# Performance work log

Measured on AMD Instinct MI355X. Metric: run time of the kernel, lower is better.

Reference implementation:

```python
import math
import jax
import jax.numpy as jnp
from jax import lax
import numpy as np

D_MODEL = 1024
BATCH = 8
SEQ = 4096
DEPTH = 4

CHUNK = 64
Q_BLOCK = 128
N_MEM = 256
MAX_STREAM_OFFSET = 4096
LN_EPS = 1e-5
RMS_EPS = 1e-6

DA_HEAD_DIM = 64
DA_V_DIM = 2 * DA_HEAD_DIM
DA_WIDTH = D_MODEL // 2
DA_HEADS = DA_WIDTH // DA_V_DIM
DA_QK = 2 * DA_HEADS * DA_HEAD_DIM
ROPE_THETA = 10000.0

RW_HEAD_DIM = 64
RW_WIDTH = D_MODEL // 4
RW_HEADS = RW_WIDTH // RW_HEAD_DIM
RW_DECAY_RANK = 32
RW_AAA_RANK = 32
RW_GATE_RANK = 64
RW_IN = 3 * RW_WIDTH + RW_DECAY_RANK + RW_AAA_RANK + RW_GATE_RANK
RW_SPLITS = tuple(int(v) for v in np.cumsum([RW_WIDTH, RW_WIDTH, RW_WIDTH, RW_DECAY_RANK, RW_AAA_RANK]))
RW_DECAY_SCALE = math.exp(-0.5)
RW_LNX_EPS = 64e-5

S5_WIDTH = D_MODEL - DA_WIDTH - RW_WIDTH
S5_GROUP_CH = 16
S5_GROUPS = S5_WIDTH // S5_GROUP_CH
S5_STATE = 64

MIX_WIDTH = DA_WIDTH + RW_WIDTH + S5_WIDTH
IN_SIZES = (DA_QK, DA_QK, DA_WIDTH, RW_IN, S5_WIDTH)
IN_WIDTH = sum(IN_SIZES)
IN_SPLITS = tuple(int(v) for v in np.cumsum(IN_SIZES)[:-1])

MEM_HEADS = 4
MEM_HEAD_DIM = D_MODEL // MEM_HEADS

D_FF = ((8 * D_MODEL // 3 + 127) // 128) * 128
FFN_CONV = 3

ALPHA = (2.0 * DEPTH) ** 0.25
BETA = (8.0 * DEPTH) ** -0.25


def layer_norm(x, g, b):
    x32 = x.astype(jnp.float32)
    mu = jnp.mean(x32, axis=-1, keepdims=True)
    var = jnp.mean(jnp.square(x32 - mu), axis=-1, keepdims=True)
    return ((x32 - mu) * lax.rsqrt(var + LN_EPS) * g + b).astype(x.dtype)


def rms_norm(x, g):
    x32 = x.astype(jnp.float32)
    y = x32 * lax.rsqrt(jnp.mean(jnp.square(x32), axis=-1, keepdims=True) + RMS_EPS)
    return (y * g).astype(x.dtype)


def rope_tables(positions):
    inv_freq = ROPE_THETA ** (-jnp.arange(0, DA_HEAD_DIM, 2, dtype=jnp.float32) / DA_HEAD_DIM)
    ang = positions.astype(jnp.float32)[..., None] * inv_freq
    ang = jnp.concatenate([ang, ang], axis=-1)
    return jnp.cos(ang), jnp.sin(ang)


def apply_rope(t, cos, sin):
    c = cos[:, :, None, None, :].astype(t.dtype)
    s = sin[:, :, None, None, :].astype(t.dtype)
    half = t.shape[-1] // 2
    rot = jnp.concatenate([-t[..., half:], t[..., :half]], axis=-1)
    return t * c + rot * s


def diff_attention(pq, pk, pv, cos, sin, lam_q1, lam_k1, lam_q2, lam_k2, subln_g, lambda_init):
    bsz, seq, _ = pq.shape
    nb = seq // Q_BLOCK
    q = apply_rope(pq.reshape(bsz, seq, DA_HEADS, 2, DA_HEAD_DIM), cos, sin) * (DA_HEAD_DIM ** -0.5)
    k = apply_rope(pk.reshape(bsz, seq, DA_HEADS, 2, DA_HEAD_DIM), cos, sin)
    q = q.transpose(3, 0, 2, 1, 4)
    k = k.transpose(3, 0, 2, 1, 4)
    v = pv.reshape(bsz, seq, DA_HEADS, DA_V_DIM).transpose(0, 2, 1, 3)
    lam = (jnp.exp(jnp.sum((lam_q1 * lam_k1).astype(jnp.float32)))
           - jnp.exp(jnp.sum((lam_q2 * lam_k2).astype(jnp.float32))) + lambda_init)
    q_blocks = q.reshape(2, bsz, DA_HEADS, nb, Q_BLOCK, DA_HEAD_DIM).transpose(3, 0, 1, 2, 4, 5)
    key_chunk = jnp.arange(seq) // CHUNK

    def block(args):
        i, qb = args
        q_chunk = (i * Q_BLOCK + jnp.arange(Q_BLOCK)) // CHUNK
        mask = key_chunk[None, :] <= q_chunk[:, None]
        s = jnp.einsum('nbhqd,nbhkd->nbhqk', qb, k).astype(jnp.float32)
        p = jax.nn.softmax(jnp.where(mask, s, -jnp.inf), axis=-1)
        attn = p[0] - lam * p[1]
        return jnp.einsum('bhqk,bhkv->bhqv', attn.astype(v.dtype), v)

    o = lax.map(block, (jnp.arange(nb), q_blocks))
    o = o.transpose(1, 2, 0, 3, 4).reshape(bsz, DA_HEADS, seq, DA_V_DIM)
    o = rms_norm(o, subln_g) * (1.0 - lambda_init)
    return o.transpose(0, 2, 1, 3).reshape(bsz, seq, DA_WIDTH)


def rwkv7_time_mix(p, mu, w0, w2, a0, a2, g2, k_k, k_a, r_k, lnx_g, lnx_b):
    bsz, seq, _ = p.shape
    prev = jnp.pad(p, ((0, 0), (1, 0), (0, 0)))[:, :-1]
    p = p + (prev - p) * mu
    r, k, v, wd, ad, gd = jnp.split(p, RW_SPLITS, axis=-1)

    def heads(t):
        return t.astype(jnp.float32).reshape(bsz, seq, RW_HEADS, RW_HEAD_DIM)

    decay = jnp.exp(-RW_DECAY_SCALE * jax.nn.sigmoid((w0 + jnp.tanh(wd) @ w2).astype(jnp.float32)))
    a = jax.nn.sigmoid((a0 + ad @ a2).astype(jnp.float32))
    g = jax.nn.sigmoid(gd) @ g2
    kk = heads(k * k_k)
    kk = kk * lax.rsqrt(jnp.maximum(jnp.sum(kk * kk, axis=-1, keepdims=True), 1e-24))
    k = k.astype(jnp.float32) * (1.0 + (a - 1.0) * k_a)
    r_h, k_h, v_h, w_h, a_h = heads(r), heads(k), heads(v), heads(decay), heads(a)

    def step(state, inp):
        r_t, w_t, k_t, v_t, kk_t, a_t = inp
        sa = jnp.einsum('bhvk,bhk->bhv', state, -kk_t)
        state = (state * w_t[:, :, None, :] + sa[..., None] * (kk_t * a_t)[:, :, None, :]
                 + v_t[..., None] * k_t[:, :, None, :])
        return state, jnp.einsum('bhvk,bhk->bhv', state, r_t)

    xs = tuple(jnp.moveaxis(t, 1, 0) for t in (r_h, w_h, k_h, v_h, kk, a_h))
    s0 = jnp.zeros((bsz, RW_HEADS, RW_HEAD_DIM, RW_HEAD_DIM), jnp.float32)
    _, y = lax.scan(step, s0, xs)
    y = jnp.moveaxis(y, 0, 1)
    mean = jnp.mean(y, axis=-1, keepdims=True)
    var = jnp.mean(jnp.square(y - mean), axis=-1, keepdims=True)
    y = ((y - mean) * lax.rsqrt(var + RW_LNX_EPS)).reshape(bsz, seq, RW_WIDTH) * lnx_g + lnx_b
    bonus = jnp.sum(r_h * k_h * r_k, axis=-1, keepdims=True) * v_h
    y = y + bonus.reshape(bsz, seq, RW_WIDTH)
    return (y * g).astype(p.dtype)


def s5_ssm(u, a_re, a_im, b_re, b_im, c_re, c_im, d_skip, log_step, glu_w, glu_b, out_g):
    bsz, seq, _ = u.shape
    u32 = u.astype(jnp.float32).reshape(bsz, seq, S5_GROUPS, S5_GROUP_CH)
    A = lax.complex(a_re.astype(jnp.float32), a_im.astype(jnp.float32))
    delta = jnp.exp(log_step.astype(jnp.float32))[:, None]
    a_bar = jnp.exp(delta * A)
    Bc = lax.complex(b_re.astype(jnp.float32), b_im.astype(jnp.float32))
    b_bar = ((a_bar - 1.0) / A)[..., None] * Bc
    bu = lax.complex(jnp.einsum('gph,blgh->blgp', jnp.real(b_bar), u32),
                     jnp.einsum('gph,blgh->blgp', jnp.imag(b_bar), u32))
    a_seq = jnp.broadcast_to(a_bar, bu.shape)

    def combine(e1, e2):
        a1, b1 = e1
        a2, b2 = e2
        return a1 * a2, a2 * b1 + b2

    _, states = lax.associative_scan(combine, (a_seq, bu), axis=1)
    Cc = lax.complex(c_re.astype(jnp.float32), c_im.astype(jnp.float32))
    y = jnp.real(jnp.einsum('ghp,blgp->blgh', Cc, states))
    y = (y + d_skip.astype(jnp.float32).reshape(S5_GROUPS, S5_GROUP_CH) * u32).reshape(bsz, seq, S5_WIDTH)
    z = jax.nn.gelu(y)
    z = z * jax.nn.sigmoid(z @ glu_w.astype(jnp.float32) + glu_b)
    return rms_norm(z, out_g).astype(u.dtype)


def memory_cross_attention(x, mem, wq, wkv, wo):
    bsz, seq, _ = x.shape
    q = (x @ wq).reshape(bsz, seq, MEM_HEADS, MEM_HEAD_DIM)
    k, v = jnp.split(mem @ wkv, 2, axis=-1)
    k = k.reshape(bsz, N_MEM, MEM_HEADS, MEM_HEAD_DIM)
    v = v.reshape(bsz, N_MEM, MEM_HEADS, MEM_HEAD_DIM)
    s = jnp.einsum('blhd,bmhd->bhlm', q, k).astype(jnp.float32) * (MEM_HEAD_DIM ** -0.5)
    p = jax.nn.softmax(s, axis=-1).astype(v.dtype)
    o = jnp.einsum('bhlm,bmhd->blhd', p, v).reshape(bsz, seq, D_MODEL)
    return o @ wo


def conv_ffn(x, w_up, conv_w, conv_b, w_down):
    seq = x.shape[1]
    a, g = jnp.split(x @ w_up, 2, axis=-1)
    ap = jnp.pad(a, ((0, 0), (FFN_CONV - 1, 0), (0, 0)))
    a = conv_b + sum(conv_w[j] * ap[:, j:j + seq] for j in range(FFN_CONV))
    return (jax.nn.silu(a) * g) @ w_down


def setup_inputs(seed: int = 0) -> dict:
    key = jax.random.key(seed)
    keys = iter(jax.random.split(key, 64))

    def normal(shape, scale):
        return scale * jax.random.normal(next(keys), shape, jnp.float32)

    def uniform(shape, lo, hi):
        return jax.random.uniform(next(keys), shape, jnp.float32, lo, hi)

    L = DEPTH
    n_idx = jnp.arange(S5_STATE, dtype=jnp.float32)
    positions = (jax.random.randint(next(keys), (BATCH, 1), 0, MAX_STREAM_OFFSET, dtype=jnp.int32)
                 + jnp.arange(SEQ, dtype=jnp.int32)[None, :])
    return {
        'x': normal((BATCH, SEQ, D_MODEL), 1.0),
        'mem': normal((BATCH, N_MEM, D_MODEL), 1.0),
        'positions': positions,
        'w_in': normal((L, D_MODEL, IN_WIDTH), D_MODEL ** -0.5),
        'da_lam_q1': normal((L, DA_HEAD_DIM), 0.1),
        'da_lam_k1': normal((L, DA_HEAD_DIM), 0.1),
        'da_lam_q2': normal((L, DA_HEAD_DIM), 0.1),
        'da_lam_k2': normal((L, DA_HEAD_DIM), 0.1),
        'da_subln_g': 1.0 + normal((L, DA_V_DIM), 0.02),
        'rw_mu': uniform((L, RW_IN), 0.0, 1.0),
        'rw_w0': normal((L, RW_WIDTH), 1.0),
        'rw_w2': normal((L, RW_DECAY_RANK, RW_WIDTH), 0.1 * RW_DECAY_RANK ** -0.5),
        'rw_a0': normal((L, RW_WIDTH), 0.1),
        'rw_a2': normal((L, RW_AAA_RANK, RW_WIDTH), 0.1 * RW_AAA_RANK ** -0.5),
        'rw_g2': normal((L, RW_GATE_RANK, RW_WIDTH), RW_GATE_RANK ** -0.5),
        'rw_k_k': 0.85 + normal((L, RW_WIDTH), 0.02),
        'rw_k_a': 1.0 + normal((L, RW_WIDTH), 0.02),
        'rw_r_k': normal((L, RW_HEADS, RW_HEAD_DIM), 0.1),
        'rw_lnx_g': 1.0 + normal((L, RW_WIDTH), 0.02),
        'rw_lnx_b': normal((L, RW_WIDTH), 0.02),
        's5_a_re': -0.5 + normal((L, S5_GROUPS, S5_STATE), 0.01),
        's5_a_im': math.pi * n_idx + normal((L, S5_GROUPS, S5_STATE), 0.01),
        's5_b_re': normal((L, S5_GROUPS, S5_STATE, S5_GROUP_CH), (2.0 * S5_GROUP_CH) ** -0.5),
        's5_b_im': normal((L, S5_GROUPS, S5_STATE, S5_GROUP_CH), (2.0 * S5_GROUP_CH) ** -0.5),
# ... rest of the reference not shown
```

## Files before the change

### kernel.hip

```cpp
#include <hip/hip_runtime.h>
#include <hip/hip_bf16.h>
#include <hip/hip_cooperative_groups.h>
#include <cstdio>
#include <cstring>
#include <cmath>
#include <cstddef>
namespace cg = cooperative_groups;

#ifndef PROBE_DUP
#define PROBE_DUP 0
#endif
#ifndef MULTI_LAUNCH
#define MULTI_LAUNCH 0
#endif

typedef unsigned short u16;
using bf16x8 = __attribute__((ext_vector_type(8))) short;
using f32x4 = __attribute__((ext_vector_type(4))) float;
using u32x4 = __attribute__((ext_vector_type(4))) unsigned;
#define DI __device__ __forceinline__

constexpr int NTOK = 32768, DM = 1024, SEQ = 4096, NBATCH = 8, DEPTH = 4;
constexpr int INW = 2688, DFF = 2816;
constexpr float ALPHA = 1.681792830507429f;
constexpr float LOG2E = 1.4426950408889634f;

enum { I_X = 0, I_MEM, I_POS, I_WIN, I_LQ1, I_LK1, I_LQ2, I_LK2, I_SUBLN, I_MU, I_W0, I_W2, I_A0, I_A2, I_G2, I_KK, I_KA, I_RK,
       I_LNXG, I_LNXB, I_SARE, I_SAIM, I_SBRE, I_SBIM, I_SCRE, I_SCIM, I_SD, I_SLOG, I_GLUW, I_GLUB, I_SOUTG, I_WOUT, I_LN1G, I_LN1B,
       I_WQ, I_WKV, I_WO, I_LN2G, I_LN2B, I_WUP, I_CONVW, I_CONVB, I_WDOWN, I_LN3G, I_LN3B, N_IN };

constexpr size_t MiB = 1024 * 1024;
constexpr size_t OFF_XB = 0;
constexpr size_t OFF_Y = 0, OFF_G = 32 * MiB, OFF_Z = 48 * MiB;
constexpr size_t OFF_WT = 64 * MiB;
constexpr size_t WT_IN = 0, WT_OUT = WT_IN + 2816ul * 1024 * 2, WT_Q = WT_OUT + 2 * MiB, WT_KV = WT_Q + 2 * MiB, WT_O = WT_KV + 4 * MiB,
                 WT_UP = WT_O + 2 * MiB, WT_DOWN = WT_UP + 11 * MiB, WT_GLU = WT_DOWN + 2816ul * 1024 * 2,
                 WT_W2T = WT_GLU + 131072, WT_A2T = WT_W2T + 16384, WT_G2T = WT_A2T + 16384;
constexpr size_t OFF_KMEM = 97 * MiB;
constexpr size_t OFF_VMEMT = 101 * MiB;
constexpr size_t OFF_MEMB = 105 * MiB;
constexpr size_t OFF_ROPE = 109 * MiB;
constexpr size_t OFF_CNT = 117 * MiB;
constexpr size_t OFF_BONUS = 118 * MiB;
constexpr size_t OFF_DR = 120 * MiB;
constexpr size_t OFF_QK = OFF_DR;
constexpr size_t OFF_RW = OFF_DR + 64 * MiB;
constexpr size_t OFF_S5 = OFF_DR + 120 * MiB;
constexpr size_t OFF_VT = OFF_DR + 136 * MiB;
constexpr size_t OFF_HCAT = OFF_DR + 168 * MiB;
constexpr size_t OFF_REC = OFF_DR + 232 * MiB;
constexpr size_t OFF_QC = OFF_DR;
constexpr size_t OFF_OC = OFF_DR + 64 * MiB;
constexpr size_t OFF_AG = OFF_DR;
constexpr size_t OFF_AF = OFF_DR + 200 * MiB;
constexpr size_t OFF_GF = OFF_AF + 3 * MiB;
constexpr size_t OFF_AL = OFF_GF + 3 * MiB;

struct Params {
  const void* in[48];
  float* xs;
  char* ws;
  float lam_init[4];
  int pad[4];
};

typedef const char __attribute__((address_space(4)))* kaptr_t;
struct PRef {
  struct In { kaptr_t ka; DI const void* operator[](int i) const { return *(const void* const __attribute__((address_space(4)))*)(ka + i * 8); } } in;
  struct Xs { kaptr_t ka; DI operator float*() const { return *(float* const __attribute__((address_space(4)))*)(ka + 384); } } xs;
  struct Ws { kaptr_t ka; DI operator char*() const { return *(char* const __attribute__((address_space(4)))*)(ka + 392); } } ws;
  struct Lam { kaptr_t ka; DI float operator[](int i) const { return *(const float __attribute__((address_space(4)))*)(ka + 400 + i * 4); } } lam_init;
  DI explicit PRef(kaptr_t k) : in{k}, xs{k}, ws{k}, lam_init{k} {}
};
static_assert(offsetof(Params, xs) == 384 && offsetof(Params, ws) == 392 && offsetof(Params, lam_init) == 400, "layout");

DI int ltid() { int t = threadIdx.x; asm volatile("" : "+v"(t)); return t; }
typedef __bf16 bf16v2 __attribute__((ext_vector_type(2)));
typedef float f32v2 __attribute__((ext_vector_type(2)));
DI unsigned pack2(float a, float b) { f32v2 v = {a, b}; return __builtin_bit_cast(unsigned, __builtin_convertvector(v, bf16v2)); }
DI u16 f2bf(float x) { return (u16)(pack2(x, 0.f) & 0xffffu); }
DI float bf2f(u16 h) { return __uint_as_float(((unsigned)h) << 16); }
DI float sigmoidf_(float x) { return 1.f / (1.f + __expf(-x)); }
DI float wave_sum(float v) {
  for (int o = 32; o > 0; o >>= 1) v += __shfl_xor(v, o);
  return v;
}
template <int CTRL> DI float dpp_f(float x) {
  return __int_as_float(__builtin_amdgcn_mov_dpp(__float_as_int(x), CTRL, 0xF, 0xF, true));
}
DI float row16_sum(float x) {
  x += dpp_f<0xB1>(x);
  x += dpp_f<0x4E>(x);
  x += dpp_f<0x141>(x);
  x += dpp_f<0x140>(x);
  return x;
}

constexpr int BM = 256, BK = 64, HALF = 128, HT = HALF * BK;

DI int lds_byte(int r, int c) {
  int st = (r >> 4) * 2 + (c >> 5), rr = r & 15, cc = c & 31, ob = rr * 64 + cc * 2;
  return st * 1024 + (ob ^ (((ob >> 9) & 1) << 5));
}
DI void stage_rc(int b, int& R, int& C) {
  int st = b / 1024, sb = b % 1024, swz = sb ^ (((sb >> 9) & 1) << 5);
  R = (st >> 1) * 16 + swz / 64; C = (st & 1) * 32 + (swz % 64) / 2;
}

struct TileDesc { const u16* A; const u16* B; int brow, bcol, sub; };
template <class TileFn, class Epi>
DI void gemm_stream(int ntiles, int lda, int ldb, int K, TileFn tile_fn, Epi epi) {
  extern __shared__ __attribute__((aligned(16))) u16 shm[];
  if (ntiles <= 0) return;
#define SA(b, h) (shm + ((b) * 2 + (h)) * HT)
#define SB(b, h) (shm + (4 + (b) * 2 + (h)) * HT)
#define STAGE(P, PTR, V, S64, HH, KREL) do { \
    const char* _p = (PTR) + ((KREL) * 128 + (size_t)(2 * (HH)) * (S64)); asm volatile("" : "+s"(_p)); \
    __builtin_amdgcn_global_load_lds((const unsigned*)(_p + (size_t)(V)), (unsigned*)((char*)(P) + tid * 16), 16, 0, 0); \
    const char* _q = (PTR) + ((KREL) * 128 + (size_t)(2 * (HH) + 1) * (S64)); asm volatile("" : "+s"(_q)); \
    __builtin_amdgcn_global_load_lds((const unsigned*)(_q + (size_t)(V)), (unsigned*)((char*)(P) + tid * 16 + 8192), 16, 0, 0); } while (0)
#define LDA(dst, b, h) for (int m = 0; m < 4; ++m) for (int k = 0; k < 2; ++k) \
    dst[m][k] = *reinterpret_cast<const bf16x8*>((char*)SA(b, h) + lds_byte(wr * 64 + m * 16 + fr, k * 32 + fq * 8))
#define LDB(dst, b, h) for (int n = 0; n < 2; ++n) for (int k = 0; k < 2; ++k) \
    dst[n][k] = *reinterpret_cast<const bf16x8*>((char*)SB(b, h) + lds_byte(wc * 32 + n * 16 + fr, k * 32 + fq * 8))
#define MMA(ai, bj, At_, Bt_) do { __builtin_amdgcn_s_setprio(1); \
    for (int m = 0; m < 4; ++m) for (int n = 0; n < 2; ++n) for (int k = 0; k < 2; ++k) \
      acc[ai][bj][m][n] = __builtin_amdgcn_mfma_f32_16x16x32_bf16(Bt_[n][k], At_[m][k], acc[ai][bj][m][n], 0, 0, 0); \
    __builtin_amdgcn_s_setprio(0); } while (0)
#define WAIT_V(n) asm volatile("s_waitcnt vmcnt(" #n ")" ::: "memory")
#define WAIT_L(n) asm volatile("s_waitcnt lgkmcnt(" #n ")" ::: "memory")
#define BAR __builtin_amdgcn_s_barrier()
#define SCHED __builtin_amdgcn_sched_barrier(0)
#define SA0(P_, K) STAGE(SA(0, 0), P_, vA, sA64, 0, K)
#define SA0H(P_, K) STAGE(SA(0, 1), P_, vA, sA64, 1, K)
#define SA1(P_, K) STAGE(SA(1, 0), P_, vA, sA64, 0, K)
#define SA1H(P_, K) STAGE(SA(1, 1), P_, vA, sA64, 1, K)
#define SB0(P_, K) STAGE(SB(0, 0), P_, vB, sB64, 0, K)
#define SB0H(P_, K) STAGE(SB(0, 1), P_, vB, sB64, 1, K)
#define SB1(P_, K) STAGE(SB(1, 0), P_, vB, sB64, 0, K)
#define SB1H(P_, K) STAGE(SB(1, 1), P_, vB, sB64, 1, K)

  const int tid = ltid();
  const int wid = tid >> 6, lane = tid & 63, wr = wid >> 2, wc = wid & 3, fr = lane & 15, fq = lane >> 4;
  unsigned vA, vB;
  { int r0, c0; stage_rc(tid * 16, r0, c0); vA = (unsigned)(r0 * lda + c0) * 2u; vB = (unsigned)(r0 * ldb + c0) * 2u; }
  const unsigned sA64 = (unsigned)lda * 128u, sB64 = (unsigned)ldb * 128u;
  const int nt = K / BK;
  TileDesc cur = tile_fn(0);
  const char* pA = (const char*)(cur.A + (long)cur.brow * lda);
  const char* pB = (const char*)(cur.B + (long)cur.bcol * ldb);
  SB0(pB, 0); SA0(pA, 0); SB0H(pB, 0); SA0H(pA, 0);
  if (wr == 1) BAR;
  WAIT_V(4); BAR;
  SB1(pB, 1); SA1(pA, 1); SB1H(pB, 1);
  WAIT_V(6); BAR;
  for (int ti = 0; ti < ntiles; ++ti) {
    const TileDesc nxt = tile_fn(ti + 1 < ntiles ? ti + 1 : ti);
    const char* pAn = (const char*)(nxt.A + (long)nxt.brow * lda);
    const char* pBn = (const char*)(nxt.B + (long)nxt.bcol * ldb);
    f32x4 acc[2][2][4][2];
    for (int a = 0; a < 2; ++a) for (int b = 0; b < 2; ++b) for (int m = 0; m < 4; ++m) for (int n = 0; n < 2; ++n) acc[a][b][m][n] = f32x4{0.f, 0.f, 0.f, 0.f};
    bf16x8 At[4][2], B0[2][2], B1[2][2];
    for (int t = 0; t < nt; t += 2) {
      const bool last = (t == nt - 2);
      const char* pA2 = last ? pAn - 256 : pA;
      const char* pB2 = last ? pBn - 256 : pB;
      LDB(B0, 0, 0); SCHED; LDA(At, 0, 0); SA1H(pA, 1);
      WAIT_L(8); BAR; WAIT_L(0); MMA(0, 0, At, B0); BAR; SCHED;
      LDB(B1, 0, 1); SB0(pB2, 2);
      BAR; WAIT_L(0); MMA(0, 1, At, B1); BAR;
      LDA(At, 0, 1); SA0(pA2, 2);
      BAR; WAIT_L(0); MMA(1, 0, At, B0); BAR; SCHED;
      SB0H(pB2, 2);
      WAIT_V(6); BAR; MMA(1, 1, At, B1); BAR;
      LDB(B0, 1, 0); SCHED; LDA(At, 1, 0); SA0H(pA2, 2);
      WAIT_L(8); BAR; WAIT_L(0); MMA(0, 0, At, B0); BAR; SCHED;
      LDB(B1, 1, 1); SB1(pB2, 3);
      BAR; WAIT_L(0); MMA(0, 1, At, B1); BAR;
      LDA(At, 1, 1); SA1(pA2, 3);
      BAR; WAIT_L(0); MMA(1, 0, At, B0); BAR; SCHED;
      SB1H(pB2, 3);
      WAIT_V(6); BAR; MMA(1, 1, At, B1); BAR;
      pA += 256; pB += 256;
    }
    if (wr == 0) BAR;
    if (epi.kind == 10) {
      const PRef pe(epi.ka);
      up_epilogue(pe, epi.lay, acc, cur.brow, cur.bcol, wr, wc, fr, fq, reinterpret_cast<float*>(reinterpret_cast<char*>(shm) + 131072));
    } else {
#pragma unroll
      for (int ai = 0; ai < 2; ++ai)
#pragma unroll
        for (int bj = 0; bj < 2; ++bj)
#pragma unroll
          for (int m = 0; m < 4; ++m)
#pragma unroll
            for (int n = 0; n < 2; ++n)
              epi(cur.sub, cur.brow + ai * HALF + wr * 64 + m * 16 + fr, cur.bcol + bj * HALF + wc * 32 + n * 16 + fq * 4, acc[ai][bj][m][n]);
    }
    WAIT_V(0);
    cur = nxt; pA = pAn; pB = pBn;
    if (wr == 1 && ti + 1 < ntiles) BAR;
  }
  __syncthreads();
#undef SA
#undef SB
}

template <int CTRL> DI float dppz(float x) {
  return __int_as_float(__builtin_amdgcn_update_dpp(0, __float_as_int(x), CTRL, 0xF, 0xF, true));
}
DI void up_epilogue(const PRef& p, int l, const f32x4 (&acc)[2][2][4][2], int brow, int bcol, int wr, int wc, int fr, int fq, float* exch) {
  char* ws = p.ws;
  u16* hmid = (u16*)(ws + OFF_AG);
  const int pm = brow >> 8, pn = bcol >> 8;
  const int cw0 = pn * 128 + wc * 32 + fq * 4;
  const float* cwp = (const float*)p.in[I_CONVW] + (size_t)l * 3 * DFF;
  const float* cbp = (const float*)p.in[I_CONVB] + (size_t)l * DFF;
#pragma unroll
  for (int ai = 0; ai < 2; ++ai)
#pragma unroll
    for (int n = 0; n < 2; ++n) {
      if (fr >= 14) {
        const f32x4 v = acc[ai][0][3][n];
        *reinterpret_cast<float4*>(exch + (((ai * 2 + wr) * 2 + (fr - 14)) * 128 + wc * 32 + n * 16 + fq * 4)) = make_float4(v[0], v[1], v[2], v[3]);
        if (ai == 1 && wr == 1)
          *reinterpret_cast<float4*>((float*)(ws + OFF_AL) + ((size_t)(pm * 2 + (fr - 14)) * DFF + cw0 + n * 16)) = make_float4(v[0], v[1], v[2], v[3]);
      }
      if (ai == 0 && wr == 0 && fr < 2) {
        const f32x4 va = acc[0][0][0][n], vg = acc[0][1][0][n];
        *reinterpret_cast<float4*>((float*)(ws + OFF_AF) + ((size_t)(pm * 2 + fr) * DFF + cw0 + n * 16)) = make_float4(va[0], va[1], va[2], va[3]);
        *reinterpret_cast<float4*>((float*)(ws + OFF_GF) + ((size_t)(pm * 2 + fr) * DFF + cw0 + n * 16)) = make_float4(vg[0], vg[1], vg[2], vg[3]);
      }
    }
  __syncthreads();
#pragma unroll
  for (int ai = 0; ai < 2; ++ai) {
    const int sp = ai * 2 + wr;
#pragma unroll
    for (int n = 0; n < 2; ++n) {
      const int c = cw0 + n * 16;
      const float4 w0 = *reinterpret_cast<const float4*>(cwp + c), w1 = *reinterpret_cast<const float4*>(cwp + DFF + c);
      const float4 w2 = *reinterpret_cast<const float4*>(cwp + 2 * DFF + c), bs = *reinterpret_cast<const float4*>(cbp + c);
      float4 p62 = make_float4(0.f, 0.f, 0.f, 0.f), p63 = p62;
      if (sp > 0) {
        p62 = *reinterpret_cast<const float4*>(exch + (((sp - 1) * 2 + 0) * 128 + wc * 32 + n * 16 + fq * 4));
        p63 = *reinterpret_cast<const float4*>(exch + (((sp - 1) * 2 + 1) * 128 + wc * 32 + n * 16 + fq * 4));
      }
      const float w0a[4] = {w0.x, w0.y, w0.z, w0.w}, w1a[4] = {w1.x, w1.y, w1.z, w1.w}, w2a[4] = {w2.x, w2.y, w2.z, w2.w}, bsa[4] = {bs.x, bs.y, bs.z, bs.w};
      const float p62a[4] = {p62.x, p62.y, p62.z, p62.w}, p63a[4] = {p63.x, p63.y, p63.z, p63.w};
#pragma unroll
      for (int m = 0; m < 4; ++m) {
        float o[4];
#pragma unroll
        for (int j = 0; j < 4; ++j) {
          const float a = acc[ai][0][m][n][j], g = acc[ai][1][m][n][j];
          float pr1 = dppz<0x111>(a), pr2 = dppz<0x112>(a);
          if (m == 0) {
            if (fr == 0) { pr1 = p63a[j]; pr2 = p62a[j]; }
            if (fr == 1) { pr2 = p63a[j]; }
          } else {
            const float am = acc[ai][0][m - 1][n][j];
            const float mir = dppz<0x140>(am);
            const float swp = dppz<0xB1>(mir);
            if (fr == 0) { pr1 = mir; }
            if (fr < 2) { pr2 = swp; }
          }
          const float cv = bsa[j] + w0a[j] * pr2 + w1a[j] * pr1 + w2a[j] * a;
          o[j] = cv * sigmoidf_(cv) * g;
        }
        uint2 ov; ov.x = pack2(o[0], o[1]); ov.y = pack2(o[2], o[3]);
        *reinterpret_cast<uint2*>(hmid + (size_t)(brow + ai * HALF + wr * 64 + m * 16 + fr) * DFF + c) = ov;
      }
    }
  }
  __syncthreads();
}

struct EpiGen {
  int kind, lay; kaptr_t ka;
  DI void operator()(int sub, int row, int col, f32x4 v) const {
    const PRef p(ka);
    if (kind == 4 || kind == 8 || kind == 12) {
      float* X = p.xs;
      float4* q = reinterpret_cast<float4*>(X + (size_t)row * DM + col);
      const float4* qi = (kind == 4 && lay == 0) ? reinterpret_cast<const float4*>((const float*)p.in[I_X] + (size_t)row * DM + col) : q;
      float4 x = *qi;
      x.x = ALPHA * x.x + v[0]; x.y = ALPHA * x.y + v[1]; x.z = ALPHA * x.z + v[2]; x.w = ALPHA * x.w + v[3];
      *q = x;
      return;
    }
    char* ws = p.ws;
    const float scale = (kind == 6) ? 0.0625f * LOG2E : 1.f;
    uint2 o; o.x = pack2(v[0] * scale, v[1] * scale); o.y = pack2(v[2] * scale, v[3] * scale);
    u16* dst;
    if (kind == 6) dst = (u16*)(ws + OFF_QC) + (size_t)row * 1024 + col;
    else if (sub == 1) dst = (u16*)(ws + OFF_VT) + (size_t)row * NTOK + col;
    else if (sub == 2) dst = (u16*)(ws + OFF_KMEM) + (size_t)row * 1024 + col;
    else if (sub == 3) dst = (u16*)(ws + OFF_VMEMT) + (size_t)row * 2048 + col;
    else if (col < 1024) dst = (u16*)(ws + OFF_QK) + (size_t)row * 1024 + col;
    else if (col < 2432) dst = (u16*)(ws + OFF_RW) + (size_t)row * 896 + (col - 1536);
    else if (col < 2688) dst = (u16*)(ws + OFF_S5) + (size_t)row * 256 + (col - 2432);
    else return;
    *reinterpret_cast<uint2*>(dst) = o;
  }
};

DI void transpose_tiles(const float* __restrict__ src, int K, int N, int Npad, u16* __restrict__ dst, int& tbase, int tile_begin, int tile_stride, bool upmap = false) {
  extern __shared__ __attribute__((aligned(16))) u16 shm[];
  float* tile = reinterpret_cast<float*>(shm);
  const int nkt = K / 64, nnt = Npad / 64, total = nkt * nnt;
  int first = tile_begin;
  if (first < tbase) { int d = tbase - first; first += ((d + tile_stride - 1) / tile_stride) * tile_stride; }
  for (int g = first; g < tbase + total; g += tile_stride) {
    int t = g - tbase; int kt = t % nkt, ntile = t / nkt; int k0 = kt * 64, n0 = ntile * 64;
    __syncthreads();
    const int tid = ltid();
#pragma unroll
    for (int r = 0; r < 2; ++r) {
      const int e = tid + r * 512, i = e >> 4, j4 = (e & 15) * 4;
      float4 v = make_float4(0.f, 0.f, 0.f, 0.f);
      const int sn0 = upmap ? ((n0 & 255) >> 7) * DFF + (n0 >> 8) * 128 + (n0 & 127) : n0;
      if (n0 + j4 < N) v = *reinterpret_cast<const float4*>(src + (size_t)(k0 + i) * N + sn0 + j4);
      tile[i * 65 + j4] = v.x; tile[i * 65 + j4 + 1] = v.y; tile[i * 65 + j4 + 2] = v.z; tile[i * 65 + j4 + 3] = v.w;
    }
    __syncthreads();
    {
      const int jn = tid >> 3, seg = tid & 7;
      const float* tp = tile + (seg * 8) * 65 + jn;
      uint4 o;
      o.x = pack2(tp[0], tp[65]); o.y = pack2(tp[2 * 65], tp[3 * 65]); o.z = pack2(tp[4 * 65], tp[5 * 65]); o.w = pack2(tp[6 * 65], tp[7 * 65]);
      *reinterpret_cast<uint4*>(dst + (size_t)(n0 + jn) * K + k0 + seg * 8) = o;
    }
  }
  tbase += total;
}

DI void phase_transposes(const PRef& p, int l) {
  char* wt = p.ws + OFF_WT;
  int tbase = 0; const int tb = blockIdx.x, ts = gridDim.x;
  transpose_tiles((const float*)p.in[I_WIN] + (size_t)l * 1024 * INW, 1024, INW, 2816, (u16*)(wt + WT_IN), tbase, tb, ts);
  transpose_tiles((const float*)p.in[I_WOUT] + (size_t)l * 1024 * 1024, 1024, 1024, 1024, (u16*)(wt + WT_OUT), tbase, tb, ts);
  transpose_tiles((const float*)p.in[I_WQ] + (size_t)l * 1024 * 1024, 1024, 1024, 1024, (u16*)(wt + WT_Q), tbase, tb, ts);
  transpose_tiles((const float*)p.in[I_WKV] + (size_t)l * 1024 * 2048, 1024, 2048, 2048, (u16*)(wt + WT_KV), tbase, tb, ts);
  transpose_tiles((const float*)p.in[I_WO] + (size_t)l * 1024 * 1024, 1024, 1024, 1024, (u16*)(wt + WT_O), tbase, tb, ts);
  transpose_tiles((const float*)p.in[I_WUP] + (size_t)l * 1024 * 5632, 1024, 5632, 5632, (u16*)(wt + WT_UP), tbase, tb, ts, true);
  transpose_tiles((const float*)p.in[I_WDOWN] + (size_t)l * 2816 * 1024, 2816, 1024, 1024, (u16*)(wt + WT_DOWN), tbase, tb, ts);
  transpose_tiles((const float*)p.in[I_GLUW] + (size_t)l * 256 * 256, 256, 256, 256, (u16*)(wt + WT_GLU), tbase, tb, ts);
  __syncthreads();
  {
    const float* w2 = (const float*)p.in[I_W2] + l * 32 * 256;
    const float* a2 = (const float*)p.in[I_A2] + l * 32 * 256;
    const float* g2 = (const float*)p.in[I_G2] + l * 64 * 256;
    u16* w2t = (u16*)(wt + WT_W2T); u16* a2t = (u16*)(wt + WT_A2T); u16* g2t = (u16*)(wt + WT_G2T);
    for (int e = blockIdx.x * 512 + ltid(); e < 256 * 128; e += gridDim.x * 512) {
      const int n = e & 255, kk = e >> 8;
      if (kk < 32) w2t[n * 32 + kk] = f2bf(w2[kk * 256 + n]);
      else if (kk < 64) a2t[n * 32 + (kk - 32)] = f2bf(a2[(kk - 32) * 256 + n]);
      else g2t[n * 64 + (kk - 64)] = f2bf(g2[(kk - 64) * 256 + n]);
    }
  }
}

DI void phase_init(const PRef& p) {
  const size_t gtid = (size_t)blockIdx.x * 512 + ltid(), gsz = (size_t)gridDim.x * 512;
  const float4* x4 = (const float4*)p.in[I_X];
  uint2* xb2 = (uint2*)(p.ws + OFF_XB);
  for (size_t i = gtid; i < (size_t)NTOK * DM / 4; i += gsz) {
    float4 v = x4[i];
    uint2 o; o.x = pack2(v.x, v.y); o.y = pack2(v.z, v.w); xb2[i] = o;
  }
  const float4* m4 = (const float4*)p.in[I_MEM];
  uint2* mb2 = (uint2*)(p.ws + OFF_MEMB);
  for (size_t i = gtid; i < (size_t)2048 * 1024 / 4; i += gsz) {
    float4 v = m4[i]; uint2 o; o.x = pack2(v.x, v.y); o.y = pack2(v.z, v.w); mb2[i] = o;
  }
  const int* pos = (const int*)p.in[I_POS];
  float* rc = (float*)(p.ws + OFF_ROPE); float* rs = rc + (size_t)NTOK * 32;
  for (size_t i = gtid; i < (size_t)NTOK * 32; i += gsz) {
    int tok = (int)(i >> 5), d = (int)(i & 31);
    float invf = exp2f(-(float)d * (13.287712379549449f / 32.f));
    float angf = (float)pos[tok] * invf;
    double rev = (double)angf * 0.15915494309189535;
    float xr = (float)((rev - rint(rev)) * 6.283185307179586);
    float sv = __sinf(xr), cv = __cosf(xr);
    rc[i] = cv; rs[i] = sv;
  }
  if (blockIdx.x == 0 && ltid() < 64) ((unsigned*)(p.ws + OFF_CNT))[ltid()] = 0u;
}

DI void phase_prep(const PRef& p, int l) {
  extern __shared__ __attribute__((aligned(16))) u16 shm[];
  float* act = reinterpret_cast<float*>(shm);
  u16* qk = (u16*)(p.ws + OFF_QK);
  const u16* rw = (const u16*)(p.ws + OFF_RW);
  const float* rc = (const float*)(p.ws + OFF_ROPE); const float* rs = rc + (size_t)NTOK * 32;
  const float* mu = (const float*)p.in[I_MU] + l * 896;
  const float* w0 = (const float*)p.in[I_W0] + l * 256;
  const float* w2 = (const float*)p.in[I_W2] + l * 32 * 256;
  const float* a0 = (const float*)p.in[I_A0] + l * 256;
  const float* a2 = (const float*)p.in[I_A2] + l * 32 * 256;
  const float* g2 = (const float*)p.in[I_G2] + l * 64 * 256;
  const float* k_k = (const float*)p.in[I_KK] + l * 256;
  const float* k_a = (const float*)p.in[I_KA] + l * 256;
  const float* r_k = (const float*)p.in[I_RK] + l * 256;
  char* rec = p.ws + OFF_REC;
  u16* gbuf = (u16*)(p.ws + OFF_G);
  float* bonus = (float*)(p.ws + OFF_BONUS);
  const int tid = ltid();
  for (int item = blockIdx.x; item < NTOK / 32; item += gridDim.x) {
    const int tk0 = item * 32;
    {
      const int hh = tid >> 5, d = tid & 31;
      const float sc = (hh < 8) ? 0.125f * LOG2E : 1.f;
      for (int i = 0; i < 32; ++i) {
        const int tok = tk0 + i;
        u16* q = qk + (size_t)tok * 1024 + hh * 64 + d;
        float t0 = bf2f(q[0]), t1 = bf2f(q[32]);
        float c = rc[(size_t)tok * 32 + d], s = rs[(size_t)tok * 32 + d];
        q[0] = f2bf((t0 * c - t1 * s) * sc);
        q[32] = f2bf((t1 * c + t0 * s) * sc);
      }
    }
    __syncthreads();
    for (int idx = tid; idx < 32 * 128; idx += 512) {
      const int i = idx >> 7, j = idx & 127, tok = tk0 + i, col = 768 + j;
      float pv = bf2f(rw[(size_t)tok * 896 + col]);
      float pp = ((tok & (SEQ - 1)) != 0) ? bf2f(rw[(size_t)(tok - 1) * 896 + col]) : 0.f;
      float ps = pv + (pp - pv) * mu[col];
      float a = (j < 32) ? tanhf(ps) : (j < 64) ? ps : sigmoidf_(ps);
      act[i * 128 + j] = a;
    }
    __syncthreads();
    const int c = tid & 255, half = tid >> 8, h = c >> 6;
    {
      float* lora = act + 32 * 128;
      const int w8 = tid >> 6, ln = tid & 63, fr = ln & 15, fq = ln >> 4;
      const u16* w2t = (const u16*)(p.ws + OFF_WT + WT_W2T);
      const u16* a2t = (const u16*)(p.ws + OFF_WT + WT_A2T);
      const u16* g2t = (const u16*)(p.ws + OFF_WT + WT_G2T);
#pragma unroll
      for (int nbi = 0; nbi < 2; ++nbi) {
        const int col0 = (w8 * 2 + nbi) * 16;
        const bf16x8 bw = *reinterpret_cast<const bf16x8*>(w2t + (size_t)(col0 + fr) * 32 + fq * 8);
        const bf16x8 ba = *reinterpret_cast<const bf16x8*>(a2t + (size_t)(col0 + fr) * 32 + fq * 8);
        const bf16x8 bg0 = *reinterpret_cast<const bf16x8*>(g2t + (size_t)(col0 + fr) * 64 + fq * 8);
        const bf16x8 bg1 = *reinterpret_cast<const bf16x8*>(g2t + (size_t)(col0 + fr) * 64 + 32 + fq * 8);
#pragma unroll
        for (int mb = 0; mb < 2; ++mb) {
          const float* ap = act + (mb * 16 + fr) * 128 + fq * 8;
          bf16x8 af[4];
#pragma unroll
          for (int ks = 0; ks < 4; ++ks) {
            const float4 f0 = *reinterpret_cast<const float4*>(ap + ks * 32), f1 = *reinterpret_cast<const float4*>(ap + ks * 32 + 4);
            af[ks] = __builtin_bit_cast(bf16x8, (u32x4{pack2(f0.x, f0.y), pack2(f0.z, f0.w), pack2(f1.x, f1.y), pack2(f1.z, f1.w)}));
          }
          const f32x4 z4 = f32x4{0.f, 0.f, 0.f, 0.f};
          f32x4 dw = __builtin_amdgcn_mfma_f32_16x16x32_bf16(bw, af[0], z4, 0, 0, 0);
          f32x4 da = __builtin_amdgcn_mfma_f32_16x16x32_bf16(ba, af[1], z4, 0, 0, 0);
          f32x4 dg = __builtin_amdgcn_mfma_f32_16x16x32_bf16(bg0, af[2], z4, 0, 0, 0);
          dg = __builtin_amdgcn_mfma_f32_16x16x32_bf16(bg1, af[3], dg, 0, 0, 0);
          float* lp = lora + (mb * 16 + fr) * 256 + col0 + fq * 4;
          *reinterpret_cast<float4*>(lp) = make_float4(dw[0], dw[1], dw[2], dw[3]);
          *reinterpret_cast<float4*>(lp + 32 * 256) = make_float4(da[0], da[1], da[2], da[3]);
          *reinterpret_cast<float4*>(lp + 2 * 32 * 256) = make_float4(dg[0], dg[1], dg[2], dg[3]);
        }
      }
    }
    __syncthreads();
    float accw[16], acca[16], accg[16];
#pragma unroll
    for (int i = 0; i < 16; ++i) {
      const float* lp = act + 32 * 128 + (half * 16 + i) * 256 + c;
      accw[i] = lp[0]; acca[i] = lp[32 * 256]; accg[i] = lp[2 * 32 * 256];
    }
    const float mur = mu[c], muk = mu[256 + c], muv = mu[512 + c];
    const float w0c = w0[c], a0c = a0[c], kkc = k_k[c], kac = k_a[c], rkc = r_k[c];
#pragma unroll
    for (int i = 0; i < 16; ++i) {
      const int tok = tk0 + half * 16 + i;
      const bool has_prev = (tok & (SEQ - 1)) != 0;
      const u16* pr_ = rw + (size_t)tok * 896;
      float r0 = bf2f(pr_[c]), k0 = bf2f(pr_[256 + c]), v0 = bf2f(pr_[512 + c]);
      float r1 = 0.f, k1 = 0.f, v1 = 0.f;
      if (has_prev) { r1 = bf2f(pr_[c - 896]); k1 = bf2f(pr_[256 + c - 896]); v1 = bf2f(pr_[512 + c - 896]); }
      float r = r0 + (r1 - r0) * mur, k = k0 + (k1 - k0) * muk, v = v0 + (v1 - v0) * muv;
      float w = __expf(-0.6065306597126334f * sigmoidf_(w0c + accw[i]));
      float a = sigmoidf_(a0c + acca[i]);
      float kk = k * kkc;
      float ss = wave_sum(kk * kk);
      kk *= rsqrtf(fmaxf(ss, 1e-24f));
      float kp = k * (1.f + (a - 1.f) * kac);
      float bb = kk * a;
      float bo = wave_sum(r * kp * rkc);
      const int b = tok >> 12, t = tok & (SEQ - 1);
      char* rp = rec + ((size_t)((b * 4 + h) * SEQ + t)) * 1152;
      const int cc = c & 63;
      reinterpret_cast<float*>(rp)[cc] = w;
      reinterpret_cast<float*>(rp + 256)[cc] = kk;
      reinterpret_cast<float*>(rp + 512)[cc] = bb;
      reinterpret_cast<u16*>(rp + 768)[cc] = f2bf(kp);
      reinterpret_cast<u16*>(rp + 896)[cc] = f2bf(r);
      reinterpret_cast<u16*>(rp + 1024)[cc] = f2bf(v);
      gbuf[(size_t)tok * 256 + c] = f2bf(accg[i]);
      if (cc == 0) bonus[(size_t)tok * 4 + h] = bo;
    }
    __syncthreads();
  }
}

template <int DK, int DV, int NQB>
struct FlashWave {
  bf16x8 qf[NQB][DK / 32];
  f32x4 o[NQB][DV / 16];
  float m[NQB], l[NQB];
  DI void init() {
#pragma unroll
    for (int qb = 0; qb < NQB; ++qb) { m[qb] = -INFINITY; l[qb] = 0.f;
#pragma unroll
      for (int d = 0; d < DV / 16; ++d) o[qb][d] = f32x4{0.f, 0.f, 0.f, 0.f}; }
  }
  DI void tile(const u16* Ks, const u16* Vts) {
    constexpr int KSTR = DK + 8, VSTR = 72;
    const int lane = ltid() & 63, fr = lane & 15, fq = lane >> 4;
    float base[NQB];
#pragma unroll
    for (int qb = 0; qb < NQB; ++qb) base[qb] = (m[qb] == -INFINITY) ? 0.f : m[qb];
    f32x4 s[4][NQB];
    __builtin_amdgcn_s_setprio(1);
#pragma unroll
    for (int kb = 0; kb < 4; ++kb) {
#pragma unroll
      for (int qb = 0; qb < NQB; ++qb) s[kb][qb] = f32x4{-base[qb], -base[qb], -base[qb], -base[qb]};
#pragma unroll
      for (int ks = 0; ks < DK / 32; ++ks) {
        bf16x8 kf = *reinterpret_cast<const bf16x8*>(Ks + (kb * 16 + fr) * KSTR + ks * 32 + fq * 8);
#pragma unroll
        for (int qb = 0; qb < NQB; ++qb) s[kb][qb] = __builtin_amdgcn_mfma_f32_16x16x32_bf16(kf, qf[qb][ks], s[kb][qb], 0, 0, 0);
      }
    }
    __builtin_amdgcn_s_setprio(0);
    bf16x8 pf[NQB][2];
#pragma unroll
    for (int qb = 0; qb < NQB; ++qb) {
      float mx = -INFINITY;
#pragma unroll
      for (int kb = 0; kb < 4; ++kb) {
#pragma unroll
        for (int j = 0; j < 4; ++j) mx = fmaxf(mx, s[kb][qb][j]); }
      mx = fmaxf(mx, __shfl_xor(mx, 16));
      mx = fmaxf(mx, __shfl_xor(mx, 32));
      const float mn = fmaxf(m[qb], base[qb] + mx);
      const bool changed = __any(mn > m[qb]);
      float sum = 0.f;
      if (changed) {
        const float delta = mn - base[qb];
        const float alpha = __builtin_amdgcn_exp2f(m[qb] - mn);
#pragma unroll
        for (int kb = 0; kb < 4; ++kb) {
#pragma unroll
          for (int j = 0; j < 4; ++j) { float e = __builtin_amdgcn_exp2f(s[kb][qb][j] - delta); s[kb][qb][j] = e; sum += e; } }
        l[qb] = l[qb] * alpha + sum;
#pragma unroll
        for (int d = 0; d < DV / 16; ++d) { o[qb][d][0] *= alpha; o[qb][d][1] *= alpha; o[qb][d][2] *= alpha; o[qb][d][3] *= alpha; }
      } else {
#pragma unroll
        for (int kb = 0; kb < 4; ++kb) {
#pragma unroll
          for (int j = 0; j < 4; ++j) { float e = __builtin_amdgcn_exp2f(s[kb][qb][j]); s[kb][qb][j] = e; sum += e; } }
        l[qb] += sum;
      }
      m[qb] = mn;
#pragma unroll
      for (int k2 = 0; k2 < 2; ++k2) {
        u32x4 pk;
        pk[0] = pack2(s[2 * k2][qb][0], s[2 * k2][qb][1]); pk[1] = pack2(s[2 * k2][qb][2], s[2 * k2][qb][3]);
        pk[2] = pack2(s[2 * k2 + 1][qb][0], s[2 * k2 + 1][qb][1]); pk[3] = pack2(s[2 * k2 + 1][qb][2], s[2 * k2 + 1][qb][3]);
        pf[qb][k2] = __builtin_bit_cast(bf16x8, pk);
      }
    }
    __builtin_amdgcn_s_setprio(1);
#pragma unroll
    for (int k2 = 0; k2 < 2; ++k2) {
#pragma unroll
      for (int d = 0; d < DV / 16; ++d) {
        const u16* vp = Vts + (d * 16 + fr) * VSTR + k2 * 32 + fq * 4;
        const uint2 h0 = *reinterpret_cast<const uint2*>(vp);
        const uint2 h1 = *reinterpret_cast<const uint2*>(vp + 16);
        const bf16x8 vfv = __builtin_bit_cast(bf16x8, (u32x4{h0.x, h0.y, h1.x, h1.y}));
#pragma unroll
        for (int qb = 0; qb < NQB; ++qb) o[qb][d] = __builtin_amdgcn_mfma_f32_16x16x32_bf16(vfv, pf[qb][k2], o[qb][d], 0, 0, 0);
      }
    }
    __builtin_amdgcn_s_setprio(0);
  }
  DI float lsum(int qb) { float t = l[qb]; t += __shfl_xor(t, 16); t += __shfl_xor(t, 32); return t; }
};

DI void diff_attn_item(const PRef& p, int l, int b, int h, int qt) {
  extern __shared__ __attribute__((aligned(16))) u16 shm[];
  u16* Ks = shm;
  u16* Vts = shm + 2 * 64 * 72;
  float* comb = reinterpret_cast<float*>(shm + 2 * 64 * 72 + 128 * 72);
  const u16* qk = (const u16*)(p.ws + OFF_QK);
  const u16* vt = (const u16*)(p.ws + OFF_VT);
  u16* hcat = (u16*)(p.ws + OFF_HCAT);
  const int tid = ltid(), w = tid >> 6, lane = tid & 63, fr = lane & 15, fq = lane >> 4;
  const int n = w >> 2, qsub = w & 3;
  const int tok0 = b * SEQ + qt * 128;
  float lam;
  {
    float a1 = ((const float*)p.in[I_LQ1])[l * 64 + lane] * ((const float*)p.in[I_LK1])[l * 64 + lane];
    float a2 = ((const float*)p.in[I_LQ2])[l * 64 + lane] * ((const float*)p.in[I_LK2])[l * 64 + lane];
    a1 = wave_sum(a1); a2 = wave_sum(a2);
    lam = __expf(a1) - __expf(a2) + p.lam_init[l];
  }
  FlashWave<64, 128, 2> fw;
  fw.init();
#pragma unroll
  for (int qb = 0; qb < 2; ++qb)
#pragma unroll
    for (int ks = 0; ks < 2; ++ks)
    fw.qf[qb][ks] = *reinterpret_cast<const bf16x8*>(qk + (size_t)(tok0 + qsub * 32 + qb * 16 + fr) * 1024 + h * 128 + n * 64 + ks * 32 + fq * 8);
  const int nkt = 2 * qt + 2;
  const int my_last = 2 * qt + (qsub >> 1);
  uint4 kreg0, kreg1, vreg0, vreg1;
  const int seg0 = tid, seg1 = tid + 512;
  const u16* kbase0 = qk + (size_t)(b * SEQ + ((seg0 >> 3) & 63)) * 1024 + 512 + h * 128 + (seg0 >> 9) * 64 + (seg0 & 7) * 8;
  const u16* kbase1 = qk + (size_t)(b * SEQ + ((seg1 >> 3) & 63)) * 1024 + 512 + h * 128 + (seg1 >> 9) * 64 + (seg1 & 7) * 8;
  const u16* vbase0 = vt + (size_t)(h * 128 + (seg0 >> 3)) * NTOK + b * SEQ + (seg0 & 7) * 8;
  const u16* vbase1 = vt + (size_t)(h * 128 + (seg1 >> 3)) * NTOK + b * SEQ + (seg1 & 7) * 8;
  u16* kdst0 = Ks + ((seg0 >> 9) * 64 + ((seg0 >> 3) & 63)) * 72 + (seg0 & 7) * 8;
  u16* kdst1 = Ks + ((seg1 >> 9) * 64 + ((seg1 >> 3) & 63)) * 72 + (seg1 & 7) * 8;
  u16* vdst0 = Vts + (seg0 >> 3) * 72 + (seg0 & 7) * 8;
  u16* vdst1 = Vts + (seg1 >> 3) * 72 + (seg1 & 7) * 8;
#define load_tile(kt) do { \
    kreg0 = *reinterpret_cast<const uint4*>(kbase0 + (size_t)(kt) * 64 * 1024); \
    kreg1 = *reinterpret_cast<const uint4*>(kbase1 + (size_t)(kt) * 64 * 1024); \
    vreg0 = *reinterpret_cast<const uint4*>(vbase0 + (kt) * 64); \
    vreg1 = *reinterpret_cast<const uint4*>(vbase1 + (kt) * 64); } while (0)
#define store_tile() do { \
    *reinterpret_cast<uint4*>(kdst0) = kreg0; *reinterpret_cast<uint4*>(kdst1) = kreg1; \
    *reinterpret_cast<uint4*>(vdst0) = vreg0; *reinterpret_cast<uint4*>(vdst1) = vreg1; } while (0)
  load_tile(0);
  for (int kt = 0; kt < nkt; ++kt) {
    __syncthreads();
    store_tile();
    __syncthreads();
    if (kt + 1 < nkt) load_tile(kt + 1);
    if (kt <= my_last) fw.tile(Ks + n * 64 * 72, Vts);
  }
  float inv[2];
#pragma unroll
  for (int qb = 0; qb < 2; ++qb) inv[qb] = 1.f / fw.lsum(qb);
  __syncthreads();
  if (n == 1) {
#pragma unroll
    for (int qb = 0; qb < 2; ++qb)
#pragma unroll
      for (int d = 0; d < 8; ++d) {
      float4 v; v.x = fw.o[qb][d][0] * inv[qb]; v.y = fw.o[qb][d][1] * inv[qb]; v.z = fw.o[qb][d][2] * inv[qb]; v.w = fw.o[qb][d][3] * inv[qb];
      *reinterpret_cast<float4*>(&comb[(qsub * 32 + qb * 16 + fr) * 132 + d * 16 + fq * 4]) = v;
    }
  }
  __syncthreads();
  if (n == 0) {
    const float* sg = (const float*)p.in[I_SUBLN] + l * 128;
    const float post = 1.f - p.lam_init[l];
#pragma unroll
    for (int qb = 0; qb < 2; ++qb) {
      float ss = 0.f;
#pragma unroll
      for (int d = 0; d < 8; ++d) {
        float4 c2 = *reinterpret_cast<const float4*>(&comb[(qsub * 32 + qb * 16 + fr) * 132 + d * 16 + fq * 4]);
        fw.o[qb][d][0] = fw.o[qb][d][0] * inv[qb] - lam * c2.x;
        fw.o[qb][d][1] = fw.o[qb][d][1] * inv[qb] - lam * c2.y;
        fw.o[qb][d][2] = fw.o[qb][d][2] * inv[qb] - lam * c2.z;
        fw.o[qb][d][3] = fw.o[qb][d][3] * inv[qb] - lam * c2.w;
        for (int j = 0; j < 4; ++j) ss += fw.o[qb][d][j] * fw.o[qb][d][j];
      }
      ss += __shfl_xor(ss, 16); ss += __shfl_xor(ss, 32);
      const float rms = rsqrtf(ss * (1.f / 128.f) + 1e-6f) * post;
      u16* op = hcat + (size_t)(tok0 + qsub * 32 + qb * 16 + fr) * 1024 + h * 128;
#pragma unroll
      for (int d = 0; d < 8; ++d) {
        const int dv = d * 16 + fq * 4;
        uint2 ov;
        ov.x = pack2(fw.o[qb][d][0] * rms * sg[dv], fw.o[qb][d][1] * rms * sg[dv + 1]);
        ov.y = pack2(fw.o[qb][d][2] * rms * sg[dv + 2], fw.o[qb][d][3] * rms * sg[dv + 3]);
        *reinterpret_cast<uint2*>(op + dv) = ov;
      }
    }
  }
  __syncthreads();
}

#undef load_tile
#undef store_tile
DI void cross_attn_item(const PRef& p, int tokblk, int h) {
  extern __shared__ __attribute__((aligned(16))) u16 shm[];
  u16* Ks = shm;
  u16* Vts = shm + 64 * 264;
  const u16* qc = (const u16*)(p.ws + OFF_QC);
  const u16* km = (const u16*)(p.ws + OFF_KMEM);
  const u16* vm = (const u16*)(p.ws + OFF_VMEMT);
  u16* oc = (u16*)(p.ws + OFF_OC);
  const int tid = ltid(), w = tid >> 6, lane = tid & 63, fr = lane & 15, fq = lane >> 4;
  const int tok0 = tokblk * 128, b = tok0 >> 12;
  FlashWave<256, 256, 1> fw;
  fw.init();
#pragma unroll
  for (int ks = 0; ks < 8; ++ks)
    fw.qf[0][ks] = *reinterpret_cast<const bf16x8*>(qc + (size_t)(tok0 + w * 16 + fr) * 1024 + h * 256 + ks * 32 + fq * 8);
  uint4 kreg0, kreg1, kreg2, kreg3, vreg0, vreg1, vreg2, vreg3;
  const u16* kbase = km + (size_t)(b * 256 + (tid >> 5)) * 1024 + h * 256 + (tid & 31) * 8;
  const u16* vbase = vm + (size_t)(h * 256 + (tid >> 3)) * 2048 + b * 256 + (tid & 7) * 8;
  u16* kdst = Ks + (tid >> 5) * 264 + (tid & 31) * 8;
  u16* vdst = Vts + (tid >> 3) * 72 + (tid & 7) * 8;
#define load_tile(kt) do { \
    kreg0 = *reinterpret_cast<const uint4*>(kbase + (size_t)((kt) * 64 + 0) * 1024); \
    kreg1 = *reinterpret_cast<const uint4*>(kbase + (size_t)((kt) * 64 + 16) * 1024); \
    kreg2 = *reinterpret_cast<const uint4*>(kbase + (size_t)((kt) * 64 + 32) * 1024); \
    kreg3 = *reinterpret_cast<const uint4*>(kbase + (size_t)((kt) * 64 + 48) * 1024); \
    vreg0 = *reinterpret_cast<const uint4*>(vbase + (size_t)0 * 2048 + (kt) * 64); \
    vreg1 = *reinterpret_cast<const uint4*>(vbase + (size_t)64 * 2048 + (kt) * 64); \
    vreg2 = *reinterpret_cast<const uint4*>(vbase + (size_t)128 * 2048 + (kt) * 64); \
// ... 569 lines not shown
```

Measured before the change: 10.78 ms.

## Fuse rotary embedding into input-projection GEMM epilogue via permuted weight rows

```diff
diff --git a/kernel.hip b/kernel.hip
--- a/kernel.hip
+++ b/kernel.hip
@@ -108,6 +108,7 @@
 }
 
 struct TileDesc { const u16* A; const u16* B; int brow, bcol, sub; };
+DI void rope_epilogue(const PRef& p, const f32x4 (&acc)[2][2][4][2], int brow, int bcol, int wr, int wc, int fr, int fq);
 template <class TileFn, class Epi>
 DI void gemm_stream(int ntiles, int lda, int ldb, int K, TileFn tile_fn, Epi epi) {
   extern __shared__ __attribute__((aligned(16))) u16 shm[];
@@ -184,7 +185,10 @@
       pA += 256; pB += 256;
     }
     if (wr == 0) BAR;
-    if (epi.kind == 10) {
+    if (epi.kind == 0 && cur.sub == 0 && cur.bcol < 1024) {
+      const PRef pe(epi.ka);
+      rope_epilogue(pe, acc, cur.brow, cur.bcol, wr, wc, fr, fq);
+    } else if (epi.kind == 10) {
       const PRef pe(epi.ka);
       up_epilogue(pe, epi.lay, acc, cur.brow, cur.bcol, wr, wc, fr, fq, reinterpret_cast<float*>(reinterpret_cast<char*>(shm) + 131072));
     } else {
@@ -277,6 +281,39 @@
   __syncthreads();
 }
 
+DI void rope_epilogue(const PRef& p, const f32x4 (&acc)[2][2][4][2], int brow, int bcol, int wr, int wc, int fr, int fq) {
+  char* ws = p.ws;
+  u16* qk = (u16*)(ws + OFF_QK);
+  const float* rc = (const float*)(ws + OFF_ROPE); const float* rs = rc + (size_t)NTOK * 32;
+  const int d0 = (wc & 1) * 16 + fq * 4;
+#pragma unroll
+  for (int ai = 0; ai < 2; ++ai)
+#pragma unroll
+    for (int m = 0; m < 4; ++m) {
+      const int tok = brow + ai * HALF + wr * 64 + m * 16 + fr;
+      const float4 c4 = *reinterpret_cast<const float4*>(rc + (size_t)tok * 32 + d0);
+      const float4 s4 = *reinterpret_cast<const float4*>(rs + (size_t)tok * 32 + d0);
+      const float ca[4] = {c4.x, c4.y, c4.z, c4.w}, sa[4] = {s4.x, s4.y, s4.z, s4.w};
+#pragma unroll
+      for (int bj = 0; bj < 2; ++bj) {
+        const int hh = (bcol >> 6) + bj * 2 + (wc >> 1);
+        const float sc = (hh < 8) ? 0.125f * LOG2E : 1.f;
+        float o0[4], o1[4];
+#pragma unroll
+        for (int j = 0; j < 4; ++j) {
+          const float t0 = acc[ai][bj][m][0][j], t1 = acc[ai][bj][m][1][j];
+          o0[j] = (t0 * ca[j] - t1 * sa[j]) * sc;
+          o1[j] = (t1 * ca[j] + t0 * sa[j]) * sc;
+        }
+        u16* dst = qk + (size_t)tok * 1024 + hh * 64 + d0;
+        uint2 v0; v0.x = pack2(o0[0], o0[1]); v0.y = pack2(o0[2], o0[3]);
+        uint2 v1; v1.x = pack2(o1[0], o1[1]); v1.y = pack2(o1[2], o1[3]);
+        *reinterpret_cast<uint2*>(dst) = v0;
+        *reinterpret_cast<uint2*>(dst + 32) = v1;
+      }
+    }
+}
+
 struct EpiGen {
   int kind, lay; kaptr_t ka;
   DI void operator()(int sub, int row, int col, f32x4 v) const {
@@ -306,7 +343,7 @@
   }
 };
 
-DI void transpose_tiles(const float* __restrict__ src, int K, int N, int Npad, u16* __restrict__ dst, int& tbase, int tile_begin, int tile_stride, bool upmap = false) {
+DI void transpose_tiles(const float* __restrict__ src, int K, int N, int Npad, u16* __restrict__ dst, int& tbase, int tile_begin, int tile_stride, bool upmap = false, int rope_rows = 0) {
   extern __shared__ __attribute__((aligned(16))) u16 shm[];
   float* tile = reinterpret_cast<float*>(shm);
   const int nkt = K / 64, nnt = Npad / 64, total = nkt * nnt;
@@ -330,7 +367,8 @@
       const float* tp = tile + (seg * 8) * 65 + jn;
       uint4 o;
       o.x = pack2(tp[0], tp[65]); o.y = pack2(tp[2 * 65], tp[3 * 65]); o.z = pack2(tp[4 * 65], tp[5 * 65]); o.w = pack2(tp[6 * 65], tp[7 * 65]);
-      *reinterpret_cast<uint4*>(dst + (size_t)(n0 + jn) * K + k0 + seg * 8) = o;
+      const int jd = (n0 < rope_rows) ? (((jn >> 4) & 1) * 32 + (jn >> 5) * 16 + (jn & 15)) : jn;
+      *reinterpret_cast<uint4*>(dst + (size_t)(n0 + jd) * K + k0 + seg * 8) = o;
     }
   }
   tbase += total;
@@ -339,7 +377,7 @@
 DI void phase_transposes(const PRef& p, int l) {
   char* wt = p.ws + OFF_WT;
   int tbase = 0; const int tb = blockIdx.x, ts = gridDim.x;
-  transpose_tiles((const float*)p.in[I_WIN] + (size_t)l * 1024 * INW, 1024, INW, 2816, (u16*)(wt + WT_IN), tbase, tb, ts);
+  transpose_tiles((const float*)p.in[I_WIN] + (size_t)l * 1024 * INW, 1024, INW, 2816, (u16*)(wt + WT_IN), tbase, tb, ts, false, 1024);
   transpose_tiles((const float*)p.in[I_WOUT] + (size_t)l * 1024 * 1024, 1024, 1024, 1024, (u16*)(wt + WT_OUT), tbase, tb, ts);
   transpose_tiles((const float*)p.in[I_WQ] + (size_t)l * 1024 * 1024, 1024, 1024, 1024, (u16*)(wt + WT_Q), tbase, tb, ts);
   transpose_tiles((const float*)p.in[I_WKV] + (size_t)l * 1024 * 2048, 1024, 2048, 2048, (u16*)(wt + WT_KV), tbase, tb, ts);
@@ -410,18 +448,6 @@
   const int tid = ltid();
   for (int item = blockIdx.x; item < NTOK / 32; item += gridDim.x) {
     const int tk0 = item * 32;
-    {
-      const int hh = tid >> 5, d = tid & 31;
-      const float sc = (hh < 8) ? 0.125f * LOG2E : 1.f;
-      for (int i = 0; i < 32; ++i) {
-        const int tok = tk0 + i;
-        u16* q = qk + (size_t)tok * 1024 + hh * 64 + d;
-        float t0 = bf2f(q[0]), t1 = bf2f(q[32]);
-        float c = rc[(size_t)tok * 32 + d], s = rs[(size_t)tok * 32 + d];
-        q[0] = f2bf((t0 * c - t1 * s) * sc);
-        q[32] = f2bf((t1 * c + t0 * s) * sc);
-      }
-    }
     __syncthreads();
     for (int idx = tid; idx < 32 * 128; idx += 512) {
       const int i = idx >> 7, j = idx & 127, tok = tk0 + i, col = 768 + j;
```

Result: faster. 10.57 ms (-2.0%).
